# Performance work log

Hardware: AMD Instinct MI355X
Metric: run time of the kernel (lower is better)

The kernel has to match this reference:

```python
"""One layer of a hybrid autoregressive decoder trunk (macaron-Conformer / gMLP / memory cross-attention).

Per layer (pre-RMSNorm, plain residual adds):
  h = x + 1/2 * SwiGLU_1(RMSNorm(x))                     half-step FFN (before token mixing)
  n = RMSNorm(h);  P = n @ W_in + b_in                   single combined input projection, columns split as
      [A_glu_value | A_glu_gate | B_u | B_v | gate_A | gate_B]
      A: GLU -> causal depthwise conv (width 31) -> LayerNorm(channels) -> swish -> proj to D
      B: GELU -> split u,v -> LayerNorm(v) -> chunked (128) causal spatial gating u * (W_s v + b), 4 head groups -> proj to D
      merge: sigmoid(gate_A) * y_A + sigmoid(gate_B) * y_B  -> W_out
  h = h + merged
  h = h + CrossAttn(RMSNorm(h), RMSNorm_mem(mem))         4 heads over 256 memory tokens
  h = h + 1/2 * SwiGLU_2(RMSNorm(h))                     half-step FFN (after token mixing)
  y = RMSNorm_final(h)
Inputs: x (BATCH, SEQ, D_MODEL) f32, mem (BATCH, 256, D_MODEL) f32, per-layer params with leading DEPTH axis.
Output: (BATCH, SEQ, D_MODEL).
"""
import math
import jax, jax.numpy as jnp
from jax import lax

D_MODEL = 1024
BATCH = 2
SEQ = 16384
DEPTH = 1

N_MEM = 256
D_FF = 2816
D_CONV = D_MODEL
CONV_WIDTH = 31
D_SGU = D_MODEL
SGU_GROUPS = 4
CHUNK = 128
X_HEADS = 4
X_HEAD_DIM = D_MODEL // X_HEADS
D_IN = 2 * D_CONV + 2 * D_SGU + 2 * D_MODEL
EPS_RMS = 1e-6
EPS_LN = 1e-5


def rms_norm(x, g):
    xf = x.astype(jnp.float32)
    y = xf * lax.rsqrt(jnp.mean(xf * xf, axis=-1, keepdims=True) + EPS_RMS)
    return (y * g.astype(jnp.float32)).astype(x.dtype)


def layer_norm(x, g, b):
    xf = x.astype(jnp.float32)
    mu = jnp.mean(xf, axis=-1, keepdims=True)
    xc = xf - mu
    var = jnp.mean(xc * xc, axis=-1, keepdims=True)
    y = xc * lax.rsqrt(var + EPS_LN)
    return (y * g.astype(jnp.float32) + b.astype(jnp.float32)).astype(x.dtype)


def swiglu(x, w_gu, w_down):
    gu = x @ w_gu
    g, u = jnp.split(gu, 2, axis=-1)
    return (jax.nn.silu(g) * u) @ w_down


def causal_depthwise_conv(a, w, b):
    c = a.shape[-1]
    y = lax.conv_general_dilated(
        a, w.astype(a.dtype)[:, None, :],
        window_strides=(1,), padding=[(CONV_WIDTH - 1, 0)],
        dimension_numbers=("NWC", "WIO", "NWC"),
        feature_group_count=c)
    return y + b.astype(a.dtype)


def conformer_conv_branch(a_val, a_gate, conv_w, conv_b, ln_g, ln_b, w_a_out):
    a = a_val * jax.nn.sigmoid(a_gate)
    a = causal_depthwise_conv(a, conv_w, conv_b)
    a = jax.nn.silu(layer_norm(a, ln_g, ln_b))
    return a @ w_a_out


def spatial_gating_branch(u, v, ln_g, ln_b, sgu_w, sgu_b, w_b_out):
    bsz, s, _ = u.shape
    u = jax.nn.gelu(u)
    v = layer_norm(jax.nn.gelu(v), ln_g, ln_b)
    n_chunks = s // CHUNK
    gd = D_SGU // SGU_GROUPS
    vc = v.reshape(bsz, n_chunks, CHUNK, SGU_GROUPS, gd)
    mask = jnp.tril(jnp.ones((CHUNK, CHUNK), dtype=bool))
    w_s = jnp.where(mask[None], sgu_w, 0.0).astype(v.dtype)
    mixed = jnp.einsum("gts,bcsgd->bctgd", w_s, vc)
    mixed = mixed + jnp.transpose(sgu_b)[None, None, :, :, None].astype(v.dtype)
    out = u * mixed.reshape(bsz, s, D_SGU)
    return out @ w_b_out


def memory_cross_attention(xn, memn, w_q, w_kv, w_o):
    bsz, s, _ = xn.shape
    q = (xn @ w_q).reshape(bsz, s, X_HEADS, X_HEAD_DIM)
    kv = memn @ w_kv
    k, v = jnp.split(kv, 2, axis=-1)
    k = k.reshape(bsz, N_MEM, X_HEADS, X_HEAD_DIM)
    v = v.reshape(bsz, N_MEM, X_HEADS, X_HEAD_DIM)
    scores = jnp.einsum("bshd,bmhd->bhsm", q.astype(jnp.float32), k.astype(jnp.float32))
    p = jax.nn.softmax(scores * (1.0 / math.sqrt(X_HEAD_DIM)), axis=-1).astype(v.dtype)
    o = jnp.einsum("bhsm,bmhd->bshd", p, v).reshape(bsz, s, D_MODEL)
    return o @ w_o


def setup_inputs(seed: int = 0) -> dict:
    key = jax.random.key(seed)
    ks = jax.random.split(key, 32)

    def dense(k, shape, fan_in):
        return jax.random.normal(k, shape, jnp.float32) * (fan_in ** -0.5)

    def gain(k, shape):
        return 1.0 + 0.02 * jax.random.normal(k, shape, jnp.float32)

    def small(k, shape):
        return 0.02 * jax.random.normal(k, shape, jnp.float32)

    L = DEPTH
    return {
        "x": jax.random.normal(ks[0], (BATCH, SEQ, D_MODEL), jnp.float32),
        "mem": jax.random.normal(ks[1], (BATCH, N_MEM, D_MODEL), jnp.float32),
        "ffn1_norm": gain(ks[2], (L, D_MODEL)),
        "ffn1_w_gu": dense(ks[3], (L, D_MODEL, 2 * D_FF), D_MODEL),
        "ffn1_w_down": dense(ks[4], (L, D_FF, D_MODEL), D_FF),
        "mix_norm": gain(ks[5], (L, D_MODEL)),
        "w_in": dense(ks[6], (L, D_MODEL, D_IN), D_MODEL),
        "b_in": small(ks[7], (L, D_IN)),
        "conv_w": dense(ks[8], (L, CONV_WIDTH, D_CONV), CONV_WIDTH),
        "conv_b": small(ks[9], (L, D_CONV)),
        "conv_ln_g": gain(ks[10], (L, D_CONV)),
        "conv_ln_b": small(ks[11], (L, D_CONV)),
        "w_a_out": dense(ks[12], (L, D_CONV, D_MODEL), D_CONV),
        "sgu_ln_g": gain(ks[13], (L, D_SGU)),
        "sgu_ln_b": small(ks[14], (L, D_SGU)),
        "sgu_w": dense(ks[15], (L, SGU_GROUPS, CHUNK, CHUNK), CHUNK),
        "sgu_b": gain(ks[16], (L, SGU_GROUPS, CHUNK)),
        "w_b_out": dense(ks[17], (L, D_SGU, D_MODEL), D_SGU),
        "w_out": dense(ks[18], (L, D_MODEL, D_MODEL), D_MODEL),
        "xattn_norm": gain(ks[19], (L, D_MODEL)),
        "mem_norm": gain(ks[20], (L, D_MODEL)),
        "w_q": dense(ks[21], (L, D_MODEL, D_MODEL), D_MODEL),
        "w_kv": dense(ks[22], (L, D_MODEL, 2 * D_MODEL), D_MODEL),
        "w_o": dense(ks[23], (L, D_MODEL, D_MODEL), D_MODEL),
        "ffn2_norm": gain(ks[24], (L, D_MODEL)),
        "ffn2_w_gu": dense(ks[25], (L, D_MODEL, 2 * D_FF), D_MODEL),
        "ffn2_w_down": dense(ks[26], (L, D_FF, D_MODEL), D_FF),
        "final_norm": gain(ks[27], (D_MODEL,)),
    }


def reference(x, mem, ffn1_norm, ffn1_w_gu, ffn1_w_down, mix_norm, w_in, b_in,
              conv_w, conv_b, conv_ln_g, conv_ln_b, w_a_out,
              sgu_ln_g, sgu_ln_b, sgu_w, sgu_b, w_b_out, w_out,
              xattn_norm, mem_norm, w_q, w_kv, w_o,
              ffn2_norm, ffn2_w_gu, ffn2_w_down, final_norm):
    split_at = [D_CONV, 2 * D_CONV, 2 * D_CONV + D_SGU, 2 * D_CONV + 2 * D_SGU,
                2 * D_CONV + 2 * D_SGU + D_MODEL]
    h = x
    for l in range(DEPTH):
        h = h + 0.5 * swiglu(rms_norm(h, ffn1_norm[l]), ffn1_w_gu[l], ffn1_w_down[l])

        n = rms_norm(h, mix_norm[l])
        p = n @ w_in[l] + b_in[l]
        a_val, a_gate, b_u, b_v, g_a, g_b = jnp.split(p, split_at, axis=-1)
        y_a = conformer_conv_branch(a_val, a_gate, conv_w[l], conv_b[l],
                                    conv_ln_g[l], conv_ln_b[l], w_a_out[l])
        y_b = spatial_gating_branch(b_u, b_v, sgu_ln_g[l], sgu_ln_b[l],
                                    sgu_w[l], sgu_b[l], w_b_out[l])
        merged = jax.nn.sigmoid(g_a) * y_a + jax.nn.sigmoid(g_b) * y_b
        h = h + merged @ w_out[l]

        h = h + memory_cross_attention(rms_norm(h, xattn_norm[l]), rms_norm(mem, mem_norm[l]),
                                       w_q[l], w_kv[l], w_o[l])

        h = h + 0.5 * swiglu(rms_norm(h, ffn2_norm[l]), ffn2_w_gu[l], ffn2_w_down[l])
    return rms_norm(h, final_norm)
```

## Files before the change

kernel.hip:

```cpp
#include <hip/hip_runtime.h>
#include <hip/hip_cooperative_groups.h>
#include <cstdio>
namespace cg = cooperative_groups;

#include <cstring>
#include <utility>
namespace pg8 {
#define PG8_LAS __attribute__((address_space(3)))
typedef unsigned short bf16_t;
typedef short bf16x8 __attribute__((ext_vector_type(8)));
typedef float f32x4 __attribute__((ext_vector_type(4)));
typedef unsigned u32x4 __attribute__((ext_vector_type(4)));
constexpr int BM = 256, BK = 64, HALF = 128, HTB = HALF * BK * 2  , STAGE_BYTES = 8 * HTB, NXCD = 8, WGM = 8;

__host__ __device__ __forceinline__ int lds_byte(int r, int c) { const int st = (r >> 4) * 2 + (c >> 5), rr = r & 15, cc = c & 31, ob = rr * 64 + cc * 2; return st * 1024 + (ob ^ (((ob >> 9) & 1) << 5)); }
__host__ __device__ __forceinline__ void stage_rc(int b, int& R, int& C) { const int st = b / 1024, sb = b % 1024, swz = sb ^ (((sb >> 9) & 1) << 5); R = (st >> 1) * 16 + swz / 64; C = (st & 1) * 32 + (swz % 64) / 2; }
__host__ __device__ __forceinline__ int perm32(int rho) { const int n = rho >> 4, i = rho & 15; return 8 * (i >> 2) + 4 * n + (i & 3); }

struct Unit { int pm, pn; };
struct Gemm { const bf16_t* A; const bf16_t* Bt; int M, N, K; };

struct StaticOrder {
    int nM, nN, nwg, G, c;
    __host__ __device__ void init(int M, int N, int G_, int c_) { nM = M / BM; nN = N / BM; nwg = nM * nN; G = G_; c = c_; }
// ... 56 lines not shown
        PG8_STAGE(PG8_SB(0, 0), cB, voffB); PG8_STAGE(PG8_SA(0, 0), cA, voffA); PG8_STAGE(PG8_SB(0, 1), cB + hstep, voffB); PG8_STAGE(PG8_SA(0, 1), cA + hstep, voffA);
        if (wr == 1) PG8_BAR;
        PG8_WAIT_V(4); PG8_BAR;
        PG8_STAGE(PG8_SB(1, 0), cB + kstep, voffB); PG8_STAGE(PG8_SA(1, 0), cA + kstep, voffA); PG8_STAGE(PG8_SB(1, 1), cB + hstep + kstep, voffB);
        PG8_WAIT_V(6); PG8_BAR;
    }
    for (;;) {
        const bool has_next = S.next(ui + 1, nxt);
        const char* nA = has_next ? (const char*)g.A + (size_t)nxt.pm * tstep : cA; const char* nB = has_next ? (const char*)g.Bt + (size_t)nxt.pn * tstep : cB;
        for (int t = 0; t < nt; t += 2) {
            const bool last = (t == nt - 2);
            const char* a1 = cA + (size_t)(t + 1) * kstep;
            const char* a2 = last ? nA : cA + (size_t)(t + 2) * kstep; const char* b2 = last ? nB : cB + (size_t)(t + 2) * kstep;
            const char* a3 = a2 + kstep; const char* b3 = b2 + kstep;
            if (last && has_next) S.a_ready(nxt);
            if constexpr (SP2) {
            PG8_LDB(B0, 0, 0); PG8_LDB(B1, 0, 1); PG8_SCHED; PG8_LDA(At, 0, 0); PG8_STAGE(PG8_SA(1, 1), a1 + hstep, voffA);
            PG8_WAIT_V(8); PG8_WAIT_L(0); PG8_BAR; PG8_MMA(0, 0, At, B0); PG8_MMA(0, 1, At, B1); PG8_BAR; PG8_SCHED;
            PG8_LDA(At, 0, 1); PG8_STAGE(PG8_SB(0, 0), b2, voffB); PG8_STAGE(PG8_SB(0, 1), b2 + hstep, voffB); PG8_STAGE(PG8_SA(0, 0), a2, voffA);
            PG8_WAIT_V(8); PG8_WAIT_L(0); PG8_BAR; PG8_MMA(1, 0, At, B0); PG8_MMA(1, 1, At, B1); PG8_BAR; PG8_SCHED;
            PG8_LDB(B0, 1, 0); PG8_LDB(B1, 1, 1); PG8_SCHED; PG8_LDA(At, 1, 0); PG8_STAGE(PG8_SA(0, 1), a2 + hstep, voffA);
            PG8_WAIT_V(8); PG8_WAIT_L(0); PG8_BAR; PG8_MMA(0, 0, At, B0); PG8_MMA(0, 1, At, B1); PG8_BAR; PG8_SCHED;
            PG8_LDA(At, 1, 1); PG8_STAGE(PG8_SB(1, 0), b3, voffB); PG8_STAGE(PG8_SB(1, 1), b3 + hstep, voffB); PG8_STAGE(PG8_SA(1, 0), a3, voffA);
            PG8_WAIT_V(8); PG8_WAIT_L(0); PG8_BAR; PG8_MMA(1, 0, At, B0); PG8_MMA(1, 1, At, B1); PG8_BAR; PG8_SCHED;
            } else {
            PG8_LDB(B0, 0, 0); PG8_SCHED; PG8_LDA(At, 0, 0); PG8_STAGE(PG8_SA(1, 1), a1 + hstep, voffA);
            PG8_WAIT_L(8); PG8_BAR; PG8_WAIT_L(0); PG8_MMA(0, 0, At, B0); PG8_BAR; PG8_SCHED;
            PG8_LDB(B1, 0, 1); PG8_STAGE(PG8_SB(0, 0), b2, voffB);
            PG8_BAR; PG8_WAIT_L(0); PG8_MMA(0, 1, At, B1); PG8_BAR;
            PG8_LDA(At, 0, 1); PG8_STAGE(PG8_SA(0, 0), a2, voffA);
// ... 53 lines not shown
constexpr size_t OW_GU1 = 0, OW_DN1 = OW_GU1 + (size_t)5632 * 1024 * 2, OW_IN = OW_DN1 + (size_t)1024 * 2816 * 2, OW_A = OW_IN + (size_t)6144 * 1024 * 2,
                 OW_B = OW_A + 2 * MiB, OW_OUT = OW_B + 2 * MiB, OW_Q = OW_OUT + 2 * MiB, OW_O = OW_Q + 2 * MiB, OW_KV = OW_O + 2 * MiB,
                 OW_GU2 = OW_KV + 4 * MiB, OW_DN2 = OW_GU2 + (size_t)5632 * 1024 * 2, OW_END = OW_DN2 + (size_t)1024 * 2816 * 2;
static_assert(OW_END <= 64 * MiB, "weights region");
constexpr size_t WS_HB = 64 * MiB;
constexpr size_t WS_R1 = 128 * MiB;
constexpr size_t SLOT = 64 * MiB;
constexpr size_t WS_SS = 448 * MiB;
constexpr size_t WS_VST = 450 * MiB;
constexpr size_t WS_KB = 454 * MiB;
constexpr size_t WS_VT = 455 * MiB;
constexpr size_t WS_MEMN = 456 * MiB;
constexpr size_t WS_END = 457 * MiB;
constexpr int LDS_BYTES = 256 * 528;

struct WDesc { const float* src; bf16_t* dst; const float* ksc; int K, Nsrc, Nout, mode; float csc; int pad; };
struct Params {
    const float* in[28]; float* out; unsigned char* ws;
    WDesc wd[11];
    int ph_lo, ph_hi;
};

__device__ __forceinline__ unsigned pk2(float lo, float hi) { unsigned r; asm volatile("v_cvt_pk_bf16_f32 %0, %1, %2" : "=v"(r) : "v"(lo), "v"(hi)); return r; }
__device__ __forceinline__ float bflo(unsigned w) { return __uint_as_float(w << 16); }
__device__ __forceinline__ float bfhi(unsigned w) { return __uint_as_float(w & 0xffff0000u); }
__device__ __forceinline__ float fsigmoid(float x) { return __builtin_amdgcn_rcpf(1.0f + __expf(-x)); }
__device__ __forceinline__ float fsilu(float x) { return x * fsigmoid(x); }
__device__ __forceinline__ float fgelu(float x) { return x * fsigmoid(1.5957691216057308f * (x + 0.044715f * x * x * x)); }
__device__ __forceinline__ float row_rs(const float* ss, int row) {
    const f32x4* p = (const f32x4*)(ss + (size_t)row * 16);
    const f32x4 a = p[0], b = p[1], c = p[2], d = p[3];
    const float s = ((a[0] + a[1]) + (a[2] + a[3])) + ((b[0] + b[1]) + (b[2] + b[3])) + ((c[0] + c[1]) + (c[2] + c[3])) + ((d[0] + d[1]) + (d[2] + d[3]));
    return rsqrtf(s * (1.0f / 1024.0f) + 1e-6f);
}
__device__ __forceinline__ float xor16_32_sum(float v) { v += __shfl_xor(v, 16); v += __shfl_xor(v, 32); return v; }

struct EpiSwiglu {
    static constexpr bool PERM = true, AFTER_DRAIN = false;
    bf16_t* out; const float* ss;
    __device__ __forceinline__ void operator()(const f32x4 (&acc)[2][2][4][2], const Unit& u, int wr, int wc, int fr, int fq) const {
        const int row0 = u.pm * 256 + wr * 64 + fr, col0 = u.pn * 128 + wc * 32 + 8 * fq;
#pragma unroll
        for (int ai = 0; ai < 2; ++ai)
#pragma unroll
            for (int m = 0; m < 4; ++m) {
                const int row = row0 + ai * 128 + m * 16; const float r = row_rs(ss, row);
                u32x4 w;
#pragma unroll
                for (int n = 0; n < 2; ++n)
#pragma unroll
                    for (int jj = 0; jj < 2; ++jj) {
                        const float g0 = r * acc[ai][0][m][n][2 * jj], g1 = r * acc[ai][0][m][n][2 * jj + 1];
                        const float u0 = r * acc[ai][1][m][n][2 * jj], u1 = r * acc[ai][1][m][n][2 * jj + 1];
                        w[n * 2 + jj] = pk2(fsilu(g0) * u0, fsilu(g1) * u1);
                    }
                *(u32x4*)(out + (size_t)row * DFF + col0) = w;
            }
    }
};
struct EpiRes {
    static constexpr bool PERM = true, AFTER_DRAIN = false;
    const float* hin; float* hout; bf16_t* hb; float* ss; float scale;
    __device__ __forceinline__ void operator()(const f32x4 (&acc)[2][2][4][2], const Unit& u, int wr, int wc, int fr, int fq) const {
        const int row0 = u.pm * 256 + wr * 64 + fr, col0 = u.pn * 256 + wc * 32 + 8 * fq;
#pragma unroll
        for (int ai = 0; ai < 2; ++ai)
#pragma unroll
            for (int m = 0; m < 4; ++m) {
                const int row = row0 + ai * 128 + m * 16; float sq = 0.f;
#pragma unroll
                for (int bj = 0; bj < 2; ++bj) {
                    const size_t o = (size_t)row * DM + col0 + bj * 128;
                    const f32x4 x0 = *(const f32x4*)(hin + o), x1 = *(const f32x4*)(hin + o + 4);
                    const f32x4 v0 = x0 + scale * acc[ai][bj][m][0], v1 = x1 + scale * acc[ai][bj][m][1];
                    *(f32x4*)(hout + o) = v0; *(f32x4*)(hout + o + 4) = v1;
                    sq += (v0[0] * v0[0] + v0[1] * v0[1]) + (v0[2] * v0[2] + v0[3] * v0[3]) + (v1[0] * v1[0] + v1[1] * v1[1]) + (v1[2] * v1[2] + v1[3] * v1[3]);
                    if (hb) { u32x4 w; w[0] = pk2(v0[0], v0[1]); w[1] = pk2(v0[2], v0[3]); w[2] = pk2(v1[0], v1[1]); w[3] = pk2(v1[2], v1[3]); *(u32x4*)(hb + o) = w; }
                }
                sq = xor16_32_sum(sq);
                if (fq == 0) ss[(size_t)row * 16 + u.pn * 4 + wc] = sq;
            }
    }
};
struct EpiWin {
    static constexpr bool PERM = true, AFTER_DRAIN = false;
    const float* ss; const float* bias; bf16_t* a_out; bf16_t* g_out; float* vst;
    __device__ __forceinline__ void operator()(const f32x4 (&acc)[2][2][4][2], const Unit& u, int wr, int wc, int fr, int fq) const {
        const int row0 = u.pm * 256 + wr * 64 + fr; const int pn = u.pn;
        if (pn < 8) {
            const int col0 = pn * 128 + wc * 32 + 8 * fq;
            const f32x4 bv0 = *(const f32x4*)(bias + col0), bv1 = *(const f32x4*)(bias + col0 + 4), bg0 = *(const f32x4*)(bias + 1024 + col0), bg1 = *(const f32x4*)(bias + 1024 + col0 + 4);
#pragma unroll
            for (int ai = 0; ai < 2; ++ai)
#pragma unroll
                for (int m = 0; m < 4; ++m) {
                    const int row = row0 + ai * 128 + m * 16; const float r = row_rs(ss, row);
                    const f32x4 v0 = r * acc[ai][0][m][0] + bv0, v1 = r * acc[ai][0][m][1] + bv1, g0 = r * acc[ai][1][m][0] + bg0, g1 = r * acc[ai][1][m][1] + bg1;
                    u32x4 w;
                    w[0] = pk2(v0[0] * fsigmoid(g0[0]), v0[1] * fsigmoid(g0[1])); w[1] = pk2(v0[2] * fsigmoid(g0[2]), v0[3] * fsigmoid(g0[3]));
                    w[2] = pk2(v1[0] * fsigmoid(g1[0]), v1[1] * fsigmoid(g1[1])); w[3] = pk2(v1[2] * fsigmoid(g1[2]), v1[3] * fsigmoid(g1[3]));
                    *(u32x4*)(a_out + (size_t)row * DM + col0) = w;
                }
        } else {
            const int idx = (pn - 8) >> 2; const int cb = ((pn - 8) & 3) * 256 + wc * 32 + 8 * fq;
            bf16_t* ob = g_out + (size_t)idx * MTOK * DM;
            f32x4 b[2][2];
#pragma unroll
            for (int bj = 0; bj < 2; ++bj) { b[bj][0] = *(const f32x4*)(bias + 2048 + idx * 1024 + cb + bj * 128); b[bj][1] = *(const f32x4*)(bias + 2048 + idx * 1024 + cb + bj * 128 + 4); }
#pragma unroll
            for (int ai = 0; ai < 2; ++ai)
#pragma unroll
                for (int m = 0; m < 4; ++m) {
                    const int row = row0 + ai * 128 + m * 16; const float r = row_rs(ss, row);
                    float s1 = 0.f, s2 = 0.f;
#pragma unroll
                    for (int bj = 0; bj < 2; ++bj) {
                        f32x4 v0 = r * acc[ai][bj][m][0] + b[bj][0], v1 = r * acc[ai][bj][m][1] + b[bj][1];
                        if (idx < 2) {
#pragma unroll
                            for (int j = 0; j < 4; ++j) { v0[j] = fgelu(v0[j]); v1[j] = fgelu(v1[j]); }
                        } else {
#pragma unroll
                            for (int j = 0; j < 4; ++j) { v0[j] = fsigmoid(v0[j]); v1[j] = fsigmoid(v1[j]); }
                        }
                        s1 += (v0[0] + v0[1]) + (v0[2] + v0[3]) + (v1[0] + v1[1]) + (v1[2] + v1[3]);
                        s2 += (v0[0] * v0[0] + v0[1] * v0[1]) + (v0[2] * v0[2] + v0[3] * v0[3]) + (v1[0] * v1[0] + v1[1] * v1[1]) + (v1[2] * v1[2] + v1[3] * v1[3]);
                        u32x4 w; w[0] = pk2(v0[0], v0[1]); w[1] = pk2(v0[2], v0[3]); w[2] = pk2(v1[0], v1[1]); w[3] = pk2(v1[2], v1[3]);
                        *(u32x4*)(ob + (size_t)row * DM + cb + bj * 128) = w;
                    }
                    if (idx == 1) {
                        s1 = xor16_32_sum(s1); s2 = xor16_32_sum(s2);
                        if (fq == 0) { f32x2 st; st[0] = s1; st[1] = s2; *(f32x2*)(vst + ((size_t)row * 16 + (pn - 12) * 4 + wc) * 2) = st; }
                    }
                }
        }
    }
};
template <int MODE> struct EpiGate {
    static constexpr bool PERM = true, AFTER_DRAIN = false;
    const bf16_t* sg; float* ya; bf16_t* ob; const float* ss;
    __device__ __forceinline__ void operator()(const f32x4 (&acc)[2][2][4][2], const Unit& u, int wr, int wc, int fr, int fq) const {
        const int row0 = u.pm * 256 + wr * 64 + fr, col0 = u.pn * 256 + wc * 32 + 8 * fq;
#pragma unroll
        for (int ai = 0; ai < 2; ++ai)
#pragma unroll
            for (int m = 0; m < 4; ++m) {
                const int row = row0 + ai * 128 + m * 16;
                float r = 1.f; if (MODE == 2) r = row_rs(ss, row);
#pragma unroll
                for (int bj = 0; bj < 2; ++bj) {
                    const size_t o = (size_t)row * DM + col0 + bj * 128;
                    f32x4 v0, v1;
                    if (MODE == 2) { v0 = r * acc[ai][bj][m][0]; v1 = r * acc[ai][bj][m][1]; }
                    else {
// ... 25 lines not shown
            const int sc0 = wmap(w.mode, n0);
            const int tk = tid >> 4, tn = (tid & 15) * 4;
#pragma unroll
            for (int i = 0; i < 2; ++i) {
                const int k = k0 + tk + 32 * i;
                f32x4 v = *(const f32x4*)(w.src + (size_t)k * w.Nsrc + sc0 + tn);
                const float sc = w.csc * (w.ksc ? w.ksc[k] : 1.0f);
                float* tp = tile + (tk + 32 * i) * 65 + tn;
                tp[0] = v[0] * sc; tp[1] = v[1] * sc; tp[2] = v[2] * sc; tp[3] = v[3] * sc;
            }
            __syncthreads();
            const int n = tid >> 3, kq = (tid & 7) * 8;
            u32x4 o;
#pragma unroll
            for (int e = 0; e < 4; ++e) o[e] = pk2(tile[(kq + 2 * e) * 65 + n], tile[(kq + 2 * e + 1) * 65 + n]);
            *(u32x4*)(w.dst + (size_t)(n0 + n) * w.K + k0 + kq) = o;
            __syncthreads();
        }
    }
    const int lane = tid & 63, gw = blockIdx.x * 8 + (tid >> 6), nw = G * 8;
    const float* x = P.in[0]; bf16_t* xb = (bf16_t*)(P.ws + WS_HB); float* ss = (float*)(P.ws + WS_SS);
    for (int row = gw; row < MTOK; row += nw) {
        float sq = 0.f;
#pragma unroll
        for (int i = 0; i < 4; ++i) {
            const f32x4 v = *(const f32x4*)(x + (size_t)row * DM + i * 256 + lane * 4);
            sq += (v[0] * v[0] + v[1] * v[1]) + (v[2] * v[2] + v[3] * v[3]);
            u32x2 o; o[0] = pk2(v[0], v[1]); o[1] = pk2(v[2], v[3]);
            *(u32x2*)(xb + (size_t)row * DM + i * 256 + lane * 4) = o;
        }
#pragma unroll
// ... 64 lines not shown
#pragma unroll
            for (int e = 0; e < 8; ++e) {
                const int pp = p8 + e, key = (pp & 32) | (((pp >> 2) & 1) << 4) | (((pp >> 3) & 3) << 2) | (pp & 3);
#pragma unroll
                for (int w = 0; w < 8; ++w) v[e] += red[(w * 64 + key) * 64 + n];
            }
            u32x4 o; o[0] = pk2(v[0], v[1]); o[1] = pk2(v[2], v[3]); o[2] = pk2(v[4], v[5]); o[3] = pk2(v[6], v[7]);
            *(u32x4*)(Vt + ((size_t)(b * 4 + h) * 256 + d0 + n) * 256 + mbase + p8) = o;
        }
    }
    __syncthreads();
}

__device__ void final_phase(const Params& P) {
    const int tid = threadIdx.x, lane = tid & 63, gw = blockIdx.x * 8 + (tid >> 6), nw = gridDim.x * 8;
    float* h = P.out; const float* ss = (const float*)(P.ws + WS_SS); const float* g = P.in[27];
    f32x4 gg[4];
#pragma unroll
    for (int i = 0; i < 4; ++i) gg[i] = *(const f32x4*)(g + i * 256 + lane * 4);
    for (int row = gw; row < MTOK; row += nw) {
        const float r = row_rs(ss, row);
#pragma unroll
        for (int i = 0; i < 4; ++i) {
            float* p = h + (size_t)row * DM + i * 256 + lane * 4;
            f32x4 v = *(const f32x4*)p; v = v * r * gg[i]; *(f32x4*)p = v;
        }
    }
}

template <int N> __device__ __forceinline__ void bfly(float (&v)[64], int lane) {
    const bool hi = (lane & N) != 0;
#pragma unroll
    for (int k = 0; k < N; ++k) { const float send = hi ? v[k] : v[k + N]; const float keep = hi ? v[k + N] : v[k]; v[k] = keep + __shfl_xor(send, N); }
}
constexpr int CT = 32, CROWS = CT + 30;
template <int S> __device__ __forceinline__ void conv_row(f32x2 (&acc)[CT], const f32x2 (&w)[31], const LAS unsigned char* lp) {
    const unsigned wv = *(const LAS unsigned*)(lp + S * 2048);
    f32x2 av; av[0] = bflo(wv); av[1] = bfhi(wv);
#pragma unroll
    for (int t = 0; t < CT; ++t) { if (S - t >= 0 && S - t <= 30) acc[t] += w[(S - t >= 0 && S - t <= 30) ? S - t : 0] * av; }
}
template <int... S> __device__ __forceinline__ void conv_all(f32x2 (&acc)[CT], const f32x2 (&w)[31], const LAS unsigned char* lp, std::integer_sequence<int, S...>) { (conv_row<S>(acc, w, lp), ...); }
__device__ void conv_phase(unsigned char* lds_g, const Params& P) {
    LAS unsigned char* lds = (LAS unsigned char*)lds_g;
    LAS float* red = (LAS float*)(lds + CROWS * 2048); LAS float* stat = red + 512;
    const int tid = threadIdx.x, lane = tid & 63, wave = tid >> 6, G = gridDim.x;
    const bf16_t* a = (const bf16_t*)(P.ws + WS_R1); bf16_t* ac = (bf16_t*)(P.ws + WS_HB);
    const float* cw = P.in[8];
    f32x2 w[31];
#pragma unroll
    for (int j = 0; j < 31; ++j) w[j] = *(const f32x2*)(cw + j * 1024 + 2 * tid);
    const f32x2 cb = *(const f32x2*)(P.in[9] + 2 * tid), lg = *(const f32x2*)(P.in[10] + 2 * tid), lb = *(const f32x2*)(P.in[11] + 2 * tid);
    for (int tile = blockIdx.x; tile < MTOK / CT; tile += G) {
        const int t0 = tile * CT, tin = t0 & (SEQ - 1);
        for (int c = tid; c < CROWS * 128; c += NTHR) {
            const int r = c >> 7, cc = c & 127;
            u32x4 v = {0u, 0u, 0u, 0u};
            if (tin - 30 + r >= 0) v = *(const u32x4*)(a + (size_t)(t0 - 30 + r) * DM + cc * 8);
            *(LAS u32x4*)(lds + r * 2048 + cc * 16) = v;
        }
        __syncthreads();
        f32x2 acc[CT];
#pragma unroll
        for (int t = 0; t < CT; ++t) acc[t] = cb;
        conv_all(acc, w, lds + tid * 4, std::make_integer_sequence<int, CROWS>{});
        float v[64];
#pragma unroll
        for (int t = 0; t < CT; ++t) { v[t] = acc[t][0] + acc[t][1]; v[32 + t] = acc[t][0] * acc[t][0] + acc[t][1] * acc[t][1]; }
        bfly<32>(v, lane); bfly<16>(v, lane); bfly<8>(v, lane); bfly<4>(v, lane); bfly<2>(v, lane); bfly<1>(v, lane);
        red[wave * 64 + lane] = v[0];
        __syncthreads();
        if (tid < 64) { float s = 0.f;
#pragma unroll
            for (int q = 0; q < 8; ++q) s += red[q * 64 + tid];
            stat[tid] = s; }
        __syncthreads();
#pragma unroll
        for (int t = 0; t < CT; ++t) {
            const float mean = stat[t] * (1.0f / 1024.0f), var = stat[32 + t] * (1.0f / 1024.0f) - mean * mean, rstd = rsqrtf(var + 1e-5f);
            const float y0 = (acc[t][0] - mean) * rstd * lg[0] + lb[0], y1 = (acc[t][1] - mean) * rstd * lg[1] + lb[1];
            *(unsigned*)(ac + (size_t)(t0 + t) * DM + 2 * tid) = pk2(fsilu(y0), fsilu(y1));
        }
    }
    __syncthreads();
}

__device__ void sgu_phase(unsigned char* lds_g, const Params& P) {
    LAS unsigned char* lds = (LAS unsigned char*)lds_g;
    LAS unsigned char* Wl = lds;
    LAS unsigned char* Vl = lds + 128 * 272;
    LAS float* stat = (LAS float*)(lds + 128 * 272 + 128 * 520);
    const int tid = threadIdx.x, lane = tid & 63, wave = tid >> 6, fr = lane & 15, fq = lane >> 4, G = gridDim.x;
    const bf16_t* gu = (const bf16_t*)(P.ws + WS_R1 + SLOT); const bf16_t* gv = (const bf16_t*)(P.ws + WS_R1 + 2 * SLOT);
    bf16_t* sb = (bf16_t*)(P.ws + WS_R1);
    const float* vst = (const float*)(P.ws + WS_VST);
    const float* lng = P.in[13]; const float* lnb = P.in[14]; const float* sw = P.in[15]; const float* sbias = P.in[16];
    int lastg = -1;
    for (int u = blockIdx.x; u < 1024; u += G) {
        const int c = u >> 2, g = u & 3;
        __syncthreads();
        if (g != lastg) {
            lastg = g;
#pragma unroll
            for (int i = 0; i < 4; ++i) {
                const int e = tid + NTHR * i, t = e >> 4, s8 = (e & 15) * 8;
                const float* sp = sw + ((size_t)g * 128 + t) * 128 + s8;
                const f32x4 x0 = *(const f32x4*)sp, x1 = *(const f32x4*)(sp + 4);
                float f[8] = {x0[0], x0[1], x0[2], x0[3], x1[0], x1[1], x1[2], x1[3]};
#pragma unroll
// ... 38 lines not shown
                for (int e = 0; e < 8; ++e) vf[db][e] = *(const LAS short*)(Vl + (32 * ks + 8 * fq + e) * 520 + (32 * wave + 16 * db + fr) * 2);
#pragma unroll
            for (int tb = 0; tb < 8; ++tb) {
                if (16 * tb + 15 >= 32 * ks) {
                    const bf16x8 wf = *(const LAS bf16x8*)(Wl + (16 * tb + fr) * 272 + (32 * ks + 8 * fq) * 2);
#pragma unroll
                    for (int db = 0; db < 2; ++db) acc[db][tb] = __builtin_amdgcn_mfma_f32_16x16x32_bf16(vf[db], wf, acc[db][tb], 0, 0, 0);
                }
            }
        }
#pragma unroll
        for (int tb = 0; tb < 8; ++tb) {
            const int t = 16 * tb + fr; const size_t row = (size_t)c * 128 + t; const float bias = sbias[g * 128 + t];
#pragma unroll
            for (int db = 0; db < 2; ++db) {
                const size_t o = row * DM + g * 256 + 32 * wave + 16 * db + 4 * fq;
                const u32x2 uu = *(const u32x2*)(gu + o);
                u32x2 w; w[0] = pk2(bflo(uu[0]) * (acc[db][tb][0] + bias), bfhi(uu[0]) * (acc[db][tb][1] + bias)); w[1] = pk2(bflo(uu[1]) * (acc[db][tb][2] + bias), bfhi(uu[1]) * (acc[db][tb][3] + bias));
                *(u32x2*)(sb + o) = w;
            }
        }
    }
    __syncthreads();
}

__device__ void attn_phase(unsigned char* lds_g, const Params& P) {
    LAS unsigned char* lds = (LAS unsigned char*)lds_g;
    const int tid = threadIdx.x, lane = tid & 63, wave = tid >> 6, fr = lane & 15, fq = lane >> 4, G = gridDim.x;
    const bf16_t* q = (const bf16_t*)(P.ws + WS_R1 + 3 * SLOT); bf16_t* o = (bf16_t*)(P.ws + WS_R1 + 4 * SLOT);
    const bf16_t* Kb = (const bf16_t*)(P.ws + WS_KB); const bf16_t* Vt = (const bf16_t*)(P.ws + WS_VT);
    for (int u = blockIdx.x; u < 512; u += G) {
        const int bh = u >> 6, qb = u & 63, b = bh >> 2, h = bh & 3;
        const size_t rowq = (size_t)b * SEQ + qb * 256 + wave * 32 + fr;
        __syncthreads();
// ... 80 lines not shown
}

template <class Epi> __device__ __forceinline__ void run_gemm(unsigned char* lds, const bf16_t* A, const bf16_t* Bt, int M, int N, int K, const Epi& E) {
    pg8::Gemm g{A, Bt, M, N, K}; pg8::StaticOrder S; S.init(M, N, (int)gridDim.x, (int)blockIdx.x);
    pg8::gemm_phase<Epi, pg8::StaticOrder, true, true>((PG8_LAS unsigned char*)lds, g, S, E);
}

__global__ void __launch_bounds__(NTHR, 2) mega_fwd(Params P) {
    extern __shared__ __attribute__((aligned(16))) unsigned char lds[];
    cg::grid_group grid = cg::this_grid();
    const int lo = P.ph_lo, hi = P.ph_hi;
    unsigned char* ws = P.ws;
    bf16_t* W = (bf16_t*)(ws + WS_W);
    bf16_t* HB = (bf16_t*)(ws + WS_HB);
    bf16_t* S0 = (bf16_t*)(ws + WS_R1), *S1 = (bf16_t*)(ws + WS_R1 + SLOT), *S3 = (bf16_t*)(ws + WS_R1 + 3 * SLOT), *S4 = (bf16_t*)(ws + WS_R1 + 4 * SLOT);
    float* YA = (float*)(ws + WS_R1 + SLOT);
    float* SS = (float*)(ws + WS_SS); float* VST = (float*)(ws + WS_VST);
#ifndef PHMASK
#define PHMASK 0x7fff
#endif
#define IN(k) (((PHMASK >> (k)) & 1) && lo <= (k) && (k) < hi)
#define SEAM(k) do { if (IN(k) && IN((k) + 1)) grid.sync(); } while (0)
    if (IN(0)) prep_phase(lds, P);
    SEAM(0);
    if (IN(1)) {
        kv_phase(lds, P);
        run_gemm(lds, HB, (const bf16_t*)((unsigned char*)W + OW_GU1), MTOK, 2 * DFF, DM, EpiSwiglu{S0, SS});
    }
    SEAM(1);
    if (IN(2)) run_gemm(lds, S0, (const bf16_t*)((unsigned char*)W + OW_DN1), MTOK, DM, DFF, EpiRes{P.in[0], P.out, HB, SS, 0.5f});
    SEAM(2);
    if (IN(3)) run_gemm(lds, HB, (const bf16_t*)((unsigned char*)W + OW_IN), MTOK, DIN, DM, EpiWin{SS, P.in[7], S0, S1, VST});
    SEAM(3);
    if (IN(4)) conv_phase(lds, P);
    SEAM(4);
    if (IN(5)) sgu_phase(lds, P);
    SEAM(5);
    if (IN(6)) run_gemm(lds, HB, (const bf16_t*)((unsigned char*)W + OW_A), MTOK, DM, DM, EpiGate<0>{S3, YA, nullptr, nullptr});
    SEAM(6);
    if (IN(7)) run_gemm(lds, S0, (const bf16_t*)((unsigned char*)W + OW_B), MTOK, DM, DM, EpiGate<1>{S4, YA, HB, nullptr});
    SEAM(7);
    if (IN(8)) run_gemm(lds, HB, (const bf16_t*)((unsigned char*)W + OW_OUT), MTOK, DM, DM, EpiRes{P.out, P.out, S0, SS, 1.0f});
    SEAM(8);
    if (IN(9)) run_gemm(lds, S0, (const bf16_t*)((unsigned char*)W + OW_Q), MTOK, DM, DM, EpiGate<2>{nullptr, nullptr, S3, SS});
    SEAM(9);
    if (IN(10)) attn_phase(lds, P);
    SEAM(10);
    if (IN(11)) run_gemm(lds, S4, (const bf16_t*)((unsigned char*)W + OW_O), MTOK, DM, DM, EpiRes{P.out, P.out, HB, SS, 1.0f});
    SEAM(11);
    if (IN(12)) run_gemm(lds, HB, (const bf16_t*)((unsigned char*)W + OW_GU2), MTOK, 2 * DFF, DM, EpiSwiglu{S0, SS});
    SEAM(12);
    if (IN(13)) run_gemm(lds, S0, (const bf16_t*)((unsigned char*)W + OW_DN2), MTOK, DM, DFF, EpiRes{P.out, P.out, nullptr, SS, 0.5f});
    SEAM(13);
    if (IN(14)) final_phase(P);
#undef IN
#undef SEAM
}
constexpr int NPHASE = 15;

#ifndef N_LAUNCH_PER_PHASE
#define N_LAUNCH_PER_PHASE 0
#endif

extern "C" void kernel_launch(void* const* d_in, const int* in_sizes, int n_in, void* d_out, int out_size, void* d_ws, size_t ws_size, hipStream_t stream) {
    static int grid_blocks = 0;
    if (!grid_blocks) {
        int dev = 0, cus = 0, per_cu = 0;
        hipGetDevice(&dev);
        hipDeviceGetAttribute(&cus, hipDeviceAttributeMultiprocessorCount, dev);
        hipFuncSetAttribute((const void*)mega_fwd, hipFuncAttributeMaxDynamicSharedMemorySize, LDS_BYTES);
        hipOccupancyMaxActiveBlocksPerMultiprocessor(&per_cu, (const void*)mega_fwd, NTHR, LDS_BYTES);
        if (per_cu < 1) { fprintf(stderr, "occupancy query says %d blocks/CU\n", per_cu); per_cu = 1; }
        grid_blocks = cus * per_cu;
        if (ws_size < WS_END || n_in != 28) fprintf(stderr, "unexpected ws_size %zu / n_in %d\n", ws_size, n_in);
    }
    Params p;
    memset(&p, 0, sizeof(p));
    for (int i = 0; i < 28; ++i) p.in[i] = (const float*)d_in[i];
    p.out = (float*)d_out; p.ws = (unsigned char*)d_ws;
    unsigned char* W = (unsigned char*)d_ws + WS_W;
    auto setw = [&](int i, int src, size_t off, int K, int Nsrc, int Nout, int mode, int ksc, float csc) {
        p.wd[i].src = (const float*)d_in[src]; p.wd[i].dst = (bf16_t*)(W + off); p.wd[i].ksc = ksc >= 0 ? (const float*)d_in[ksc] : nullptr;
        p.wd[i].K = K; p.wd[i].Nsrc = Nsrc; p.wd[i].Nout = Nout; p.wd[i].mode = mode; p.wd[i].csc = csc; p.wd[i].pad = 0; };
    setw(0, 3, OW_GU1, 1024, 5632, 5632, 1, 2, 1.0f);
    setw(1, 4, OW_DN1, 2816, 1024, 1024, 0, -1, 1.0f);
    setw(2, 6, OW_IN, 1024, 6144, 6144, 2, 5, 1.0f);
    setw(3, 12, OW_A, 1024, 1024, 1024, 0, -1, 1.0f);
    setw(4, 17, OW_B, 1024, 1024, 1024, 0, -1, 1.0f);
    setw(5, 18, OW_OUT, 1024, 1024, 1024, 0, -1, 1.0f);
    setw(6, 21, OW_Q, 1024, 1024, 1024, 0, 19, 0.0625f);
    setw(7, 23, OW_O, 1024, 1024, 1024, 0, -1, 1.0f);
    setw(8, 22, OW_KV, 1024, 2048, 2048, 0, -1, 1.0f);
    setw(9, 25, OW_GU2, 1024, 5632, 5632, 1, 24, 1.0f);
    setw(10, 26, OW_DN2, 2816, 1024, 1024, 0, -1, 1.0f);
#if N_LAUNCH_PER_PHASE
    for (int ph = 0; ph < NPHASE; ++ph) {
        p.ph_lo = ph; p.ph_hi = ph + 1;
        hipLaunchKernelGGL(mega_fwd, dim3(grid_blocks), dim3(NTHR), LDS_BYTES, stream, p);
    }
#else
    p.ph_lo = 0; p.ph_hi = NPHASE;
    void* args[] = {&p};
    hipError_t e = hipLaunchCooperativeKernel((const void*)mega_fwd, dim3(grid_blocks), dim3(NTHR), args, LDS_BYTES, stream);
    if (e != hipSuccess) fprintf(stderr, "cooperative launch failed: %s (grid %d)\n", hipGetErrorString(e), grid_blocks);
#endif
}
```

Baseline: 2.651 ms.

## Fuse A/B output projections via mid-K gate rescale, keep residual in bf16

Merges the two D×D branch output projections into one K=2048 GEMM over a concatenated [y_A|y_B] buffer. Halfway through K the accumulator is rescaled by sigmoid(gate_A)/sigmoid(gate_B), and the epilogue multiplies by sigmoid(gate_B), so the f32 YA round trip and one GEMM disappear. The residual stream is kept in bf16 instead of f32, the conv and SGU phases share one grid-sync stage, and the output buffer is reused as scratch. This lowers memory traffic and the number of phases, but adds rounding error from the bf16 residual and from dividing by the gate.

```diff
diff --git a/kernel.hip b/kernel.hip
--- a/kernel.hip
+++ b/kernel.hip
@@ -94,6 +94,7 @@
             const char* a2 = last ? nA : cA + (size_t)(t + 2) * kstep; const char* b2 = last ? nB : cB + (size_t)(t + 2) * kstep;
             const char* a3 = a2 + kstep; const char* b3 = b2 + kstep;
             if (last && has_next) S.a_ready(nxt);
+            if constexpr (Epi::MIDK) { if (t == (nt >> 1)) E.mid(acc, cur, wr, wc, fr, fq); }
             if constexpr (SP2) {
             PG8_LDB(B0, 0, 0); PG8_LDB(B1, 0, 1); PG8_SCHED; PG8_LDA(At, 0, 0); PG8_STAGE(PG8_SA(1, 1), a1 + hstep, voffA);
             PG8_WAIT_V(8); PG8_WAIT_L(0); PG8_BAR; PG8_MMA(0, 0, At, B0); PG8_MMA(0, 1, At, B1); PG8_BAR; PG8_SCHED;
@@ -177,7 +178,7 @@
 constexpr size_t WS_END = 457 * MiB;
 constexpr int LDS_BYTES = 256 * 528;
 
-struct WDesc { const float* src; bf16_t* dst; const float* ksc; int K, Nsrc, Nout, mode; float csc; int pad; };
+struct WDesc { const float* src; bf16_t* dst; const float* ksc; int K, Nsrc, Nout, mode; float csc; int ldd; };
 struct Params {
     const float* in[28]; float* out; unsigned char* ws;
     WDesc wd[11];
@@ -199,7 +200,7 @@
 __device__ __forceinline__ float xor16_32_sum(float v) { v += __shfl_xor(v, 16); v += __shfl_xor(v, 32); return v; }
 
 struct EpiSwiglu {
-    static constexpr bool PERM = true, AFTER_DRAIN = false;
+    static constexpr bool PERM = true, AFTER_DRAIN = false, MIDK = false;
     bf16_t* out; const float* ss;
     __device__ __forceinline__ void operator()(const f32x4 (&acc)[2][2][4][2], const Unit& u, int wr, int wc, int fr, int fq) const {
         const int row0 = u.pm * 256 + wr * 64 + fr, col0 = u.pn * 128 + wc * 32 + 8 * fq;
@@ -222,8 +223,8 @@
     }
 };
 struct EpiRes {
-    static constexpr bool PERM = true, AFTER_DRAIN = false;
-    const float* hin; float* hout; bf16_t* hb; float* ss; float scale;
+    static constexpr bool PERM = true, AFTER_DRAIN = false, MIDK = false;
+    bf16_t* h; float* ss; float scale;
     __device__ __forceinline__ void operator()(const f32x4 (&acc)[2][2][4][2], const Unit& u, int wr, int wc, int fr, int fq) const {
         const int row0 = u.pm * 256 + wr * 64 + fr, col0 = u.pn * 256 + wc * 32 + 8 * fq;
 #pragma unroll
@@ -234,11 +235,11 @@
 #pragma unroll
                 for (int bj = 0; bj < 2; ++bj) {
                     const size_t o = (size_t)row * DM + col0 + bj * 128;
-                    const f32x4 x0 = *(const f32x4*)(hin + o), x1 = *(const f32x4*)(hin + o + 4);
+                    const u32x4 x = *(const u32x4*)(h + o);
+                    f32x4 x0, x1; x0[0] = bflo(x[0]); x0[1] = bfhi(x[0]); x0[2] = bflo(x[1]); x0[3] = bfhi(x[1]); x1[0] = bflo(x[2]); x1[1] = bfhi(x[2]); x1[2] = bflo(x[3]); x1[3] = bfhi(x[3]);
                     const f32x4 v0 = x0 + scale * acc[ai][bj][m][0], v1 = x1 + scale * acc[ai][bj][m][1];
-                    *(f32x4*)(hout + o) = v0; *(f32x4*)(hout + o + 4) = v1;
                     sq += (v0[0] * v0[0] + v0[1] * v0[1]) + (v0[2] * v0[2] + v0[3] * v0[3]) + (v1[0] * v1[0] + v1[1] * v1[1]) + (v1[2] * v1[2] + v1[3] * v1[3]);
-                    if (hb) { u32x4 w; w[0] = pk2(v0[0], v0[1]); w[1] = pk2(v0[2], v0[3]); w[2] = pk2(v1[0], v1[1]); w[3] = pk2(v1[2], v1[3]); *(u32x4*)(hb + o) = w; }
+                    u32x4 w; w[0] = pk2(v0[0], v0[1]); w[1] = pk2(v0[2], v0[3]); w[2] = pk2(v1[0], v1[1]); w[3] = pk2(v1[2], v1[3]); *(u32x4*)(h + o) = w;
                 }
                 sq = xor16_32_sum(sq);
                 if (fq == 0) ss[(size_t)row * 16 + u.pn * 4 + wc] = sq;
@@ -246,8 +247,8 @@
     }
 };
 struct EpiWin {
-    static constexpr bool PERM = true, AFTER_DRAIN = false;
-    const float* ss; const float* bias; bf16_t* a_out; bf16_t* g_out; float* vst;
+    static constexpr bool PERM = true, AFTER_DRAIN = false, MIDK = false;
+    const float* ss; const float* bias; bf16_t* a_out; bf16_t* g_out; float* vst; bf16_t* xr;
     __device__ __forceinline__ void operator()(const f32x4 (&acc)[2][2][4][2], const Unit& u, int wr, int wc, int fr, int fq) const {
         const int row0 = u.pm * 256 + wr * 64 + fr; const int pn = u.pn;
         if (pn < 8) {
@@ -266,7 +267,7 @@
                 }
         } else {
             const int idx = (pn - 8) >> 2; const int cb = ((pn - 8) & 3) * 256 + wc * 32 + 8 * fq;
-            bf16_t* ob = g_out + (size_t)idx * MTOK * DM;
+            bf16_t* ob = idx == 0 ? xr : g_out + (size_t)idx * MTOK * DM; const int ldo = idx == 0 ? 2 * DM : DM;
             f32x4 b[2][2];
 #pragma unroll
             for (int bj = 0; bj < 2; ++bj) { b[bj][0] = *(const f32x4*)(bias + 2048 + idx * 1024 + cb + bj * 128); b[bj][1] = *(const f32x4*)(bias + 2048 + idx * 1024 + cb + bj * 128 + 4); }
@@ -289,7 +290,7 @@
                         s1 += (v0[0] + v0[1]) + (v0[2] + v0[3]) + (v1[0] + v1[1]) + (v1[2] + v1[3]);
                         s2 += (v0[0] * v0[0] + v0[1] * v0[1]) + (v0[2] * v0[2] + v0[3] * v0[3]) + (v1[0] * v1[0] + v1[1] * v1[1]) + (v1[2] * v1[2] + v1[3] * v1[3]);
                         u32x4 w; w[0] = pk2(v0[0], v0[1]); w[1] = pk2(v0[2], v0[3]); w[2] = pk2(v1[0], v1[1]); w[3] = pk2(v1[2], v1[3]);
-                        *(u32x4*)(ob + (size_t)row * DM + cb + bj * 128) = w;
+                        *(u32x4*)(ob + (size_t)row * ldo + cb + bj * 128) = w;
                     }
                     if (idx == 1) {
                         s1 = xor16_32_sum(s1); s2 = xor16_32_sum(s2);
@@ -299,8 +300,47 @@
         }
     }
 };
+struct EpiDual {
+    static constexpr bool PERM = true, AFTER_DRAIN = false, MIDK = true;
+    const bf16_t* sga; const bf16_t* sgb; bf16_t* ob;
+    __device__ __forceinline__ void mid(f32x4 (&acc)[2][2][4][2], const Unit& u, int wr, int wc, int fr, int fq) const {
+        int row0 = u.pm * 256 + wr * 64 + fr; const int col0 = u.pn * 256 + wc * 32 + 8 * fq;
+        asm volatile("" : "+v"(row0));
+#pragma unroll
+        for (int ai = 0; ai < 2; ++ai)
+#pragma unroll
+            for (int m = 0; m < 4; ++m)
+#pragma unroll
+                for (int bj = 0; bj < 2; ++bj) {
+                    const size_t o = (size_t)(row0 + ai * 128 + m * 16) * DM + col0 + bj * 128;
+                    const u32x4 ga = *(const u32x4*)(sga + o), gb = *(const u32x4*)(sgb + o);
+#pragma unroll
+                    for (int e = 0; e < 4; ++e) {
+                        const float r0 = bflo(ga[e]) * __builtin_amdgcn_rcpf(bflo(gb[e])), r1 = bfhi(ga[e]) * __builtin_amdgcn_rcpf(bfhi(gb[e]));
+                        acc[ai][bj][m][e >> 1][(e & 1) * 2] *= r0; acc[ai][bj][m][e >> 1][(e & 1) * 2 + 1] *= r1;
+                    }
+                    if (bj == 1 && (m & 1)) __builtin_amdgcn_sched_barrier(0);
+                }
+    }
+    __device__ __forceinline__ void operator()(const f32x4 (&acc)[2][2][4][2], const Unit& u, int wr, int wc, int fr, int fq) const {
+        const int row0 = u.pm * 256 + wr * 64 + fr, col0 = u.pn * 256 + wc * 32 + 8 * fq;
+#pragma unroll
+        for (int ai = 0; ai < 2; ++ai)
+#pragma unroll
+            for (int m = 0; m < 4; ++m)
+#pragma unroll
+                for (int bj = 0; bj < 2; ++bj) {
+                    const size_t o = (size_t)(row0 + ai * 128 + m * 16) * DM + col0 + bj * 128;
+                    const u32x4 gb = *(const u32x4*)(sgb + o);
+                    const f32x4 a0 = acc[ai][bj][m][0], a1 = acc[ai][bj][m][1];
+                    u32x4 w; w[0] = pk2(a0[0] * bflo(gb[0]), a0[1] * bfhi(gb[0])); w[1] = pk2(a0[2] * bflo(gb[1]), a0[3] * bfhi(gb[1]));
+                    w[2] = pk2(a1[0] * bflo(gb[2]), a1[1] * bfhi(gb[2])); w[3] = pk2(a1[2] * bflo(gb[3]), a1[3] * bfhi(gb[3]));
+                    *(u32x4*)(ob + o) = w;
+                }
+    }
+};
 template <int MODE> struct EpiGate {
-    static constexpr bool PERM = true, AFTER_DRAIN = false;
+    static constexpr bool PERM = true, AFTER_DRAIN = false, MIDK = false;
     const bf16_t* sg; float* ya; bf16_t* ob; const float* ss;
     __device__ __forceinline__ void operator()(const f32x4 (&acc)[2][2][4][2], const Unit& u, int wr, int wc, int fr, int fq) const {
         const int row0 = u.pm * 256 + wr * 64 + fr, col0 = u.pn * 256 + wc * 32 + 8 * fq;
@@ -356,7 +396,7 @@
             u32x4 o;
 #pragma unroll
             for (int e = 0; e < 4; ++e) o[e] = pk2(tile[(kq + 2 * e) * 65 + n], tile[(kq + 2 * e + 1) * 65 + n]);
-            *(u32x4*)(w.dst + (size_t)(n0 + n) * w.K + k0 + kq) = o;
+            *(u32x4*)(w.dst + (size_t)(n0 + n) * w.ldd + k0 + kq) = o;
             __syncthreads();
         }
     }
@@ -451,7 +491,7 @@
 
 __device__ void final_phase(const Params& P) {
     const int tid = threadIdx.x, lane = tid & 63, gw = blockIdx.x * 8 + (tid >> 6), nw = gridDim.x * 8;
-    float* h = P.out; const float* ss = (const float*)(P.ws + WS_SS); const float* g = P.in[27];
+    const bf16_t* h = (const bf16_t*)(P.ws + WS_HB); float* out = P.out; const float* ss = (const float*)(P.ws + WS_SS); const float* g = P.in[27];
     f32x4 gg[4];
 #pragma unroll
     for (int i = 0; i < 4; ++i) gg[i] = *(const f32x4*)(g + i * 256 + lane * 4);
@@ -459,8 +499,9 @@
         const float r = row_rs(ss, row);
 #pragma unroll
         for (int i = 0; i < 4; ++i) {
-            float* p = h + (size_t)row * DM + i * 256 + lane * 4;
-            f32x4 v = *(const f32x4*)p; v = v * r * gg[i]; *(f32x4*)p = v;
+            const u32x2 x = *(const u32x2*)(h + (size_t)row * DM + i * 256 + lane * 4);
+            f32x4 v; v[0] = bflo(x[0]); v[1] = bfhi(x[0]); v[2] = bflo(x[1]); v[3] = bfhi(x[1]);
+            *(f32x4*)(out + (size_t)row * DM + i * 256 + lane * 4) = v * r * gg[i];
         }
     }
 }
@@ -482,7 +523,7 @@
     LAS unsigned char* lds = (LAS unsigned char*)lds_g;
     LAS float* red = (LAS float*)(lds + CROWS * 2048); LAS float* stat = red + 512;
     const int tid = threadIdx.x, lane = tid & 63, wave = tid >> 6, G = gridDim.x;
-    const bf16_t* a = (const bf16_t*)(P.ws + WS_R1); bf16_t* ac = (bf16_t*)(P.ws + WS_HB);
+    const bf16_t* a = (const bf16_t*)(P.ws + WS_R1); bf16_t* ac = (bf16_t*)P.out;
     const float* cw = P.in[8];
     f32x2 w[31];
 #pragma unroll
@@ -490,11 +531,12 @@
     const f32x2 cb = *(const f32x2*)(P.in[9] + 2 * tid), lg = *(const f32x2*)(P.in[10] + 2 * tid), lb = *(const f32x2*)(P.in[11] + 2 * tid);
     for (int tile = blockIdx.x; tile < MTOK / CT; tile += G) {
         const int t0 = tile * CT, tin = t0 & (SEQ - 1);
-        for (int c = tid; c < CROWS * 128; c += NTHR) {
-            const int r = c >> 7, cc = c & 127;
+#pragma unroll
+        for (int i = 0; i < 16; ++i) {
+            const int c = tid + NTHR * i, r = c >> 7, cc = c & 127;
             u32x4 v = {0u, 0u, 0u, 0u};
-            if (tin - 30 + r >= 0) v = *(const u32x4*)(a + (size_t)(t0 - 30 + r) * DM + cc * 8);
-            *(LAS u32x4*)(lds + r * 2048 + cc * 16) = v;
+            if (r < CROWS && tin - 30 + r >= 0) v = *(const u32x4*)(a + (size_t)(t0 - 30 + r) * DM + cc * 8);
+            if (r < CROWS) *(LAS u32x4*)(lds + r * 2048 + cc * 16) = v;
         }
         __syncthreads();
         f32x2 acc[CT];
@@ -516,7 +558,7 @@
         for (int t = 0; t < CT; ++t) {
             const float mean = stat[t] * (1.0f / 1024.0f), var = stat[32 + t] * (1.0f / 1024.0f) - mean * mean, rstd = rsqrtf(var + 1e-5f);
             const float y0 = (acc[t][0] - mean) * rstd * lg[0] + lb[0], y1 = (acc[t][1] - mean) * rstd * lg[1] + lb[1];
-            *(unsigned*)(ac + (size_t)(t0 + t) * DM + 2 * tid) = pk2(fsilu(y0), fsilu(y1));
+            *(unsigned*)(ac + (size_t)(t0 + t) * (2 * DM) + 2 * tid) = pk2(fsilu(y0), fsilu(y1));
         }
     }
     __syncthreads();
@@ -528,8 +570,8 @@
     LAS unsigned char* Vl = lds + 128 * 272;
     LAS float* stat = (LAS float*)(lds + 128 * 272 + 128 * 520);
     const int tid = threadIdx.x, lane = tid & 63, wave = tid >> 6, fr = lane & 15, fq = lane >> 4, G = gridDim.x;
-    const bf16_t* gu = (const bf16_t*)(P.ws + WS_R1 + SLOT); const bf16_t* gv = (const bf16_t*)(P.ws + WS_R1 + 2 * SLOT);
-    bf16_t* sb = (bf16_t*)(P.ws + WS_R1);
+    const bf16_t* gv = (const bf16_t*)(P.ws + WS_R1 + 2 * SLOT);
+    bf16_t* xr = (bf16_t*)P.out + DM;
     const float* vst = (const float*)(P.ws + WS_VST);
     const float* lng = P.in[13]; const float* lnb = P.in[14]; const float* sw = P.in[15]; const float* sbias = P.in[16];
     int lastg = -1;
@@ -598,10 +640,10 @@
             const int t = 16 * tb + fr; const size_t row = (size_t)c * 128 + t; const float bias = sbias[g * 128 + t];
 #pragma unroll
             for (int db = 0; db < 2; ++db) {
-                const size_t o = row * DM + g * 256 + 32 * wave + 16 * db + 4 * fq;
-                const u32x2 uu = *(const u32x2*)(gu + o);
+                const size_t o = row * (2 * DM) + g * 256 + 32 * wave + 16 * db + 4 * fq;
+                const u32x2 uu = *(const u32x2*)(xr + o);
                 u32x2 w; w[0] = pk2(bflo(uu[0]) * (acc[db][tb][0] + bias), bfhi(uu[0]) * (acc[db][tb][1] + bias)); w[1] = pk2(bflo(uu[1]) * (acc[db][tb][2] + bias), bfhi(uu[1]) * (acc[db][tb][3] + bias));
-                *(u32x2*)(sb + o) = w;
+                *(u32x2*)(xr + o) = w;
             }
         }
     }
@@ -712,10 +754,10 @@
     bf16_t* W = (bf16_t*)(ws + WS_W);
     bf16_t* HB = (bf16_t*)(ws + WS_HB);
     bf16_t* S0 = (bf16_t*)(ws + WS_R1), *S1 = (bf16_t*)(ws + WS_R1 + SLOT), *S3 = (bf16_t*)(ws + WS_R1 + 3 * SLOT), *S4 = (bf16_t*)(ws + WS_R1 + 4 * SLOT);
-    float* YA = (float*)(ws + WS_R1 + SLOT);
+    bf16_t* X = (bf16_t*)P.out;
     float* SS = (float*)(ws + WS_SS); float* VST = (float*)(ws + WS_VST);
 #ifndef PHMASK
-#define PHMASK 0x7fff
+#define PHMASK 0x1fff
 #endif
 #define IN(k) (((PHMASK >> (k)) & 1) && lo <= (k) && (k) < hi)
 #define SEAM(k) do { if (IN(k) && IN((k) + 1)) grid.sync(); } while (0)
@@ -726,36 +768,35 @@
         run_gemm(lds, HB, (const bf16_t*)((unsigned char*)W + OW_GU1), MTOK, 2 * DFF, DM, EpiSwiglu{S0, SS});
     }
     SEAM(1);
-    if (IN(2)) run_gemm(lds, S0, (const bf16_t*)((unsigned char*)W + OW_DN1), MTOK, DM, DFF, EpiRes{P.in[0], P.out, HB, SS, 0.5f});
+    if (IN(2)) run_gemm(lds, S0, (const bf16_t*)((unsigned char*)W + OW_DN1), MTOK, DM, DFF, EpiRes{HB, SS, 0.5f});
     SEAM(2);
-    if (IN(3)) run_gemm(lds, HB, (const bf16_t*)((unsigned char*)W + OW_IN), MTOK, DIN, DM, EpiWin{SS, P.in[7], S0, S1, VST});
+    if (IN(3)) run_gemm(lds, HB, (const bf16_t*)((unsigned char*)W + OW_IN), MTOK, DIN, DM, EpiWin{SS, P.in[7], S0, S1, VST, X + DM});
     SEAM(3);
-    if (IN(4)) conv_phase(lds, P);
+    if (IN(4)) { conv_phase(lds, P); sgu_phase(lds, P); }
     SEAM(4);
-    if (IN(5)) sgu_phase(lds, P);
+    if (IN(5)) run_gemm(lds, X, (const bf16_t*)((unsigned char*)W + OW_A), MTOK, DM, 2 * DM, EpiDual{S3, S4, S1});
     SEAM(5);
-    if (IN(6)) run_gemm(lds, HB, (const bf16_t*)((unsigned char*)W + OW_A), MTOK, DM, DM, EpiGate<0>{S3, YA, nullptr, nullptr});
+    if (IN(6)) run_gemm(lds, S1, (const bf16_t*)((unsigned char*)W + OW_OUT), MTOK, DM, DM, EpiRes{HB, SS, 1.0f});
     SEAM(6);
-    if (IN(7)) run_gemm(lds, S0, (const bf16_t*)((unsigned char*)W + OW_B), MTOK, DM, DM, EpiGate<1>{S4, YA, HB, nullptr});
+    if (IN(7)) run_gemm(lds, HB, (const bf16_t*)((unsigned char*)W + OW_Q), MTOK, DM, DM, EpiGate<2>{nullptr, nullptr, S3, SS});
     SEAM(7);
-    if (IN(8)) run_gemm(lds, HB, (const bf16_t*)((unsigned char*)W + OW_OUT), MTOK, DM, DM, EpiRes{P.out, P.out, S0, SS, 1.0f});
+    if (IN(8)) attn_phase(lds, P);
     SEAM(8);
-    if (IN(9)) run_gemm(lds, S0, (const bf16_t*)((unsigned char*)W + OW_Q), MTOK, DM, DM, EpiGate<2>{nullptr, nullptr, S3, SS});
+    if (IN(9)) run_gemm(lds, S4, (const bf16_t*)((unsigned char*)W + OW_O), MTOK, DM, DM, EpiRes{HB, SS, 1.0f});
     SEAM(9);
-    if (IN(10)) attn_phase(lds, P);
+    if (IN(10)) run_gemm(lds, HB, (const bf16_t*)((unsigned char*)W + OW_GU2), MTOK, 2 * DFF, DM, EpiSwiglu{S0, SS});
     SEAM(10);
-    if (IN(11)) run_gemm(lds, S4, (const bf16_t*)((unsigned char*)W + OW_O), MTOK, DM, DM, EpiRes{P.out, P.out, HB, SS, 1.0f});
+    if (IN(11)) run_gemm(lds, S0, (const bf16_t*)((unsigned char*)W + OW_DN2), MTOK, DM, DFF, EpiRes{HB, SS, 0.5f});
     SEAM(11);
-    if (IN(12)) run_gemm(lds, HB, (const bf16_t*)((unsigned char*)W + OW_GU2), MTOK, 2 * DFF, DM, EpiSwiglu{S0, SS});
-    SEAM(12);
-    if (IN(13)) run_gemm(lds, S0, (const bf16_t*)((unsigned char*)W + OW_DN2), MTOK, DM, DFF, EpiRes{P.out, P.out, nullptr, SS, 0.5f});
-    SEAM(13);
-    if (IN(14)) final_phase(P);
+    if (IN(12)) final_phase(P);
 #undef IN
 #undef SEAM
 }
-constexpr int NPHASE = 15;
-
+constexpr int NPHASE = 13;
+
+#ifndef DBL
+#define DBL 0
+#endif
 #ifndef N_LAUNCH_PER_PHASE
 #define N_LAUNCH_PER_PHASE 0
 #endif
@@ -779,12 +820,13 @@
     unsigned char* W = (unsigned char*)d_ws + WS_W;
     auto setw = [&](int i, int src, size_t off, int K, int Nsrc, int Nout, int mode, int ksc, float csc) {
         p.wd[i].src = (const float*)d_in[src]; p.wd[i].dst = (bf16_t*)(W + off); p.wd[i].ksc = ksc >= 0 ? (const float*)d_in[ksc] : nullptr;
-        p.wd[i].K = K; p.wd[i].Nsrc = Nsrc; p.wd[i].Nout = Nout; p.wd[i].mode = mode; p.wd[i].csc = csc; p.wd[i].pad = 0; };
+        p.wd[i].K = K; p.wd[i].Nsrc = Nsrc; p.wd[i].Nout = Nout; p.wd[i].mode = mode; p.wd[i].csc = csc; p.wd[i].ldd = K; };
     setw(0, 3, OW_GU1, 1024, 5632, 5632, 1, 2, 1.0f);
     setw(1, 4, OW_DN1, 2816, 1024, 1024, 0, -1, 1.0f);
     setw(2, 6, OW_IN, 1024, 6144, 6144, 2, 5, 1.0f);
     setw(3, 12, OW_A, 1024, 1024, 1024, 0, -1, 1.0f);
-    setw(4, 17, OW_B, 1024, 1024, 1024, 0, -1, 1.0f);
+    setw(4, 17, OW_A + 2048, 1024, 1024, 1024, 0, -1, 1.0f);
+    p.wd[3].ldd = 2048; p.wd[4].ldd = 2048;
     setw(5, 18, OW_OUT, 1024, 1024, 1024, 0, -1, 1.0f);
     setw(6, 21, OW_Q, 1024, 1024, 1024, 0, 19, 0.0625f);
     setw(7, 23, OW_O, 1024, 1024, 1024, 0, -1, 1.0f);
@@ -794,7 +836,7 @@
 #if N_LAUNCH_PER_PHASE
     for (int ph = 0; ph < NPHASE; ++ph) {
         p.ph_lo = ph; p.ph_hi = ph + 1;
-        hipLaunchKernelGGL(mega_fwd, dim3(grid_blocks), dim3(NTHR), LDS_BYTES, stream, p);
+        for (int r = 0; r <= ((DBL >> ph) & 1); ++r) hipLaunchKernelGGL(mega_fwd, dim3(grid_blocks), dim3(NTHR), LDS_BYTES, stream, p);
     }
 #else
     p.ph_lo = 0; p.ph_hi = NPHASE;
```

After: 2.409 ms. 1.1x faster.
